# Performance work log

Measured on AMD Instinct MI355X. Metric: run time of the kernel, lower is better.

## Reference

```python
"""Hybrid decoder trunk: DEPTH layers, each a single adaLN-modulated mixer sub-layer with DeepNorm post-LayerNorm.

Each layer runs three causal token mixers in parallel on the same modulated, normalised input h:
  A) stick-breaking attention (8 heads x 64), strictly causal, no softmax, no positional encoding;
  B) HGRN2 gated linear recurrence with 128x128 state expansion (4 heads), chunkwise form, layer-wise forget-gate lower bound;
  C) short gated depthwise width-3 causal convolution (512 channels).
All branch inputs, per-branch SiLU gate paths and the three per-channel merge gates come from ONE combined input projection.
Each branch is projected to D_MODEL, the three are merged by sigmoid gates, then one output projection.
Residual: x <- LayerNorm(alpha * x + (1 + gate_c) * y), alpha = (2*DEPTH)^(1/4).

Inputs:  x (BATCH, SEQ, D_MODEL), c (BATCH, D_MODEL), per-layer parameters stacked on a leading DEPTH axis.
Output:  (BATCH, SEQ, D_MODEL).
"""
import jax
import jax.numpy as jnp
from jax import lax
import numpy as np

D_MODEL = 1024
BATCH = 8
SEQ = 2048
DEPTH = 2

SB_HEADS = 8
SB_HEAD_DIM = 64
SB_WIDTH = SB_HEADS * SB_HEAD_DIM
SB_BLOCK = 128
HG_HEADS = 4
HG_HEAD_DIM = 128
HG_WIDTH = HG_HEADS * HG_HEAD_DIM
HG_CHUNK = 64
CONV_WIDTH = 512
CONV_K = 3
N_BRANCH = 3
IN_COLS = 4 * SB_WIDTH + 4 * HG_WIDTH + 4 * CONV_WIDTH + N_BRANCH * D_MODEL
LN_EPS = 1e-5
RMS_EPS = 1e-6


def _standardize(x):
    """Parameter-free LayerNorm over the last axis, float32 statistics, returns float32."""
    xf = x.astype(jnp.float32)
    mu = jnp.mean(xf, axis=-1, keepdims=True)
    xc = xf - mu
    var = jnp.mean(xc * xc, axis=-1, keepdims=True)
    return xc * lax.rsqrt(var + LN_EPS)


def _stick_breaking(q, k, v):
    """q, k, v: (B, S, H, dh). Returns (B, S, H, dh) float32.
    A[t,s] = sigmoid(z_ts) * prod_{s<j<t} (1 - sigmoid(z_tj)), s < t, z = q.k / sqrt(dh)."""
    B, S, H, dh = q.shape
    scale = dh ** -0.5
    qf = q.astype(jnp.float32)
    kf = k.astype(jnp.float32)
    vf = v.astype(jnp.float32)
    outs = []
    for blk in range(S // SB_BLOCK):
        t0 = blk * SB_BLOCK
        t1 = t0 + SB_BLOCK
        z = jnp.einsum('bthd,bshd->bhts', qf[:, t0:t1], kf[:, :t1]) * scale
        mask = jnp.arange(t1)[None, :] < (t0 + jnp.arange(SB_BLOCK))[:, None]
        log_1m_beta = jnp.where(mask, -jax.nn.softplus(z), 0.0)
        log_surv = lax.cumsum(log_1m_beta, axis=3, reverse=True) - log_1m_beta
        a = jnp.where(mask, jnp.exp(jax.nn.log_sigmoid(z) + log_surv), 0.0)
        outs.append(jnp.einsum('bhts,bshd->bthd', a, vf[:, :t1]))
    return jnp.concatenate(outs, axis=1)


def _hgrn2(q, f_pre, i_in, lb):
    """q, f_pre: (B,S,H,dk); i_in: (B,S,H,dv); lb: (H,dk) lower bound.
    f = lb + (1-lb) sigmoid(f_pre); S_t = diag(f_t) S_{t-1} + (1-f_t) i_t^T; o_t = S_t^T q_t.
    Chunkwise: exact in-chunk decays, recurrent state carried across chunks. Returns (B,S,H,dv) float32."""
    B, S, H, dk = q.shape
    dv = i_in.shape[-1]
    n_chunks = S // HG_CHUNK
    f = lb + (1.0 - lb) * jax.nn.sigmoid(f_pre.astype(jnp.float32))
    k = 1.0 - f
    g = jnp.log(f)

    def to_chunks(a):
        return a.reshape(B, n_chunks, HG_CHUNK, H, a.shape[-1]).transpose(1, 0, 3, 2, 4)

    qc = to_chunks(q.astype(jnp.float32))
    kc = to_chunks(k)
    vc = to_chunks(i_in.astype(jnp.float32))
    bc = jnp.cumsum(to_chunks(g), axis=3)
    causal = jnp.tril(jnp.ones((HG_CHUNK, HG_CHUNK), dtype=bool))

    def step(state, inp):
        q_c, k_c, v_c, b_c = inp
        inter = jnp.einsum('bhtd,bhde->bhte', q_c * jnp.exp(b_c), state)
        diff = b_c[:, :, :, None, :] - b_c[:, :, None, :, :]
        decay = jnp.exp(jnp.where(causal[:, :, None], diff, -jnp.inf))
        scores = jnp.einsum('bhtsd,bhsd->bhts', q_c[:, :, :, None, :] * decay, k_c)
        intra = jnp.einsum('bhts,bhse->bhte', scores, v_c)
        b_end = b_c[:, :, -1, :]
        k_dec = k_c * jnp.exp(b_end[:, :, None, :] - b_c)
        new_state = jnp.exp(b_end)[..., None] * state + jnp.einsum('bhsd,bhse->bhde', k_dec, v_c)
        return new_state, inter + intra

    state0 = jnp.zeros((B, H, dk, dv), jnp.float32)
    _, o = lax.scan(step, state0, (qc, kc, vc, bc))
    return o.transpose(1, 0, 3, 2, 4).reshape(B, S, H, dv)


def _short_conv(u, w):
    """Causal depthwise conv over positions. u: (B,S,C), w: (K,C). y_t = sum_k w[k] u_{t-K+1+k}."""
    ch = u.shape[-1]
    return lax.conv_general_dilated(
        u, w[:, None, :].astype(u.dtype), window_strides=(1,), padding=[(CONV_K - 1, 0)],
        dimension_numbers=('NWC', 'WIO', 'NWC'), feature_group_count=ch)


def setup_inputs(seed: int = 0) -> dict:
    key = jax.random.key(seed)
    ks = jax.random.split(key, 12)
    beta = (8.0 * DEPTH) ** -0.25

    def nrm(k, shape, scale):
        return jax.random.normal(k, shape, jnp.float32) * scale

    return {
        "x": nrm(ks[0], (BATCH, SEQ, D_MODEL), 1.0),
        "c": nrm(ks[1], (BATCH, D_MODEL), 1.0),
        "w_mod": nrm(ks[2], (DEPTH, D_MODEL, 3 * D_MODEL), 0.2 * D_MODEL ** -0.5),
        "b_mod": nrm(ks[3], (DEPTH, 3 * D_MODEL), 0.01),
        "w_in": nrm(ks[4], (DEPTH, D_MODEL, IN_COLS), D_MODEL ** -0.5),
        "conv_w": nrm(ks[5], (DEPTH, CONV_K, CONV_WIDTH), CONV_K ** -0.5),
        "hgrn_norm_w": 1.0 + nrm(ks[6], (DEPTH, HG_HEAD_DIM), 0.02),
        "lower_bounds": nrm(ks[7], (DEPTH, HG_WIDTH), 0.1),
        "w_branch": nrm(ks[8], (DEPTH, N_BRANCH, SB_WIDTH, D_MODEL), beta * SB_WIDTH ** -0.5),
        "w_out": nrm(ks[9], (DEPTH, D_MODEL, D_MODEL), beta * D_MODEL ** -0.5),
        "ln_g": 1.0 + nrm(ks[10], (DEPTH, D_MODEL), 0.02),
        "ln_b": nrm(ks[11], (DEPTH, D_MODEL), 0.02),
    }


def reference(x, c, w_mod, b_mod, w_in, conv_w, hgrn_norm_w, lower_bounds, w_branch, w_out, ln_g, ln_b):
    B, S, D = x.shape
    dt = x.dtype
    alpha = (2.0 * DEPTH) ** 0.25
    p = jax.nn.softmax(lower_bounds.astype(jnp.float32), axis=0)
    lbs = jnp.cumsum(p, axis=0) - p[0:1]
    sizes = [SB_WIDTH] * 4 + [HG_WIDTH] * 4 + [CONV_WIDTH] * 4 + [D_MODEL] * N_BRANCH
    splits = np.cumsum(sizes[:-1]).tolist()

    for l in range(DEPTH):
        mod = (c @ w_mod[l] + b_mod[l])[:, None, :]
        shift, scale, gate = jnp.split(mod.astype(jnp.float32), 3, axis=-1)
        h = (_standardize(x) * (1.0 + scale) + shift).astype(dt)

        proj = h @ w_in[l]
        (q_a, k_a, v_a, z_a, q_b, f_b, i_b, z_b,
         pre_c, post_c, u_c, z_c, g_a, g_b, g_c) = jnp.split(proj, splits, axis=-1)

        o_a = _stick_breaking(q_a.reshape(B, S, SB_HEADS, SB_HEAD_DIM),
                              k_a.reshape(B, S, SB_HEADS, SB_HEAD_DIM),
                              v_a.reshape(B, S, SB_HEADS, SB_HEAD_DIM)).reshape(B, S, SB_WIDTH)
        y_a = (o_a * jax.nn.silu(z_a.astype(jnp.float32))).astype(dt)

        o_b = _hgrn2(jax.nn.silu(q_b).reshape(B, S, HG_HEADS, HG_HEAD_DIM),
                     f_b.reshape(B, S, HG_HEADS, HG_HEAD_DIM),
                     i_b.reshape(B, S, HG_HEADS, HG_HEAD_DIM),
                     lbs[l].reshape(HG_HEADS, HG_HEAD_DIM))
        o_b = o_b * lax.rsqrt(jnp.mean(o_b * o_b, axis=-1, keepdims=True) + RMS_EPS)
        o_b = (o_b * hgrn_norm_w[l].astype(jnp.float32)).reshape(B, S, HG_WIDTH)
        y_b = (o_b * jax.nn.silu(z_b.astype(jnp.float32))).astype(dt)

        y_c = post_c * _short_conv(pre_c * u_c, conv_w[l]) * jax.nn.silu(z_c)

        merged = (jax.nn.sigmoid(g_a) * (y_a @ w_branch[l, 0])
                  + jax.nn.sigmoid(g_b) * (y_b @ w_branch[l, 1])
                  + jax.nn.sigmoid(g_c) * (y_c.astype(dt) @ w_branch[l, 2]))
        y = (merged @ w_out[l]).astype(jnp.float32)

        r = alpha * x.astype(jnp.float32) + (1.0 + gate) * y
        x = (_standardize(r) * ln_g[l] + ln_b[l]).astype(dt)
    return x
```

## Files before the change

### kernel.hip

```cpp
#include <hip/hip_runtime.h>
#include <hip/hip_cooperative_groups.h>
#include <cstdio>
#include <cstdint>
namespace cg = cooperative_groups;

#define LAS __attribute__((address_space(3)))
typedef unsigned short bf16_t;
typedef short bf16x8 __attribute__((ext_vector_type(8)));
typedef short s16x4 __attribute__((ext_vector_type(4)));
typedef float f32x2 __attribute__((ext_vector_type(2)));
typedef float f32x4 __attribute__((ext_vector_type(4)));
typedef float f32x16 __attribute__((ext_vector_type(16)));
typedef unsigned u32x2 __attribute__((ext_vector_type(2)));
typedef unsigned u32x4 __attribute__((ext_vector_type(4)));

constexpr int D_MODEL = 1024, BATCH = 8, SEQ = 2048, DEPTH = 2, M_TOK = BATCH * SEQ;
constexpr int IN_COLS = 9216, MIX_COLS = 6144;
constexpr int PITCH = 7168;
constexpr size_t PITCHB = (size_t)PITCH * 2;
constexpr int C_QA = 0, C_KA = 512, C_VA = 1024, C_ZA = 1536, C_QB = 2048, C_FB = 2560, C_IB = 3072, C_ZB = 3584, C_PU = 4096  , C_PZ = 4608  , C_ZC = 5632  , C_H = 6144;
constexpr int C_MERGED = 4096;
constexpr float LN_EPS = 1e-5f, RMS_EPS = 1e-6f;
constexpr float LOG2E = 1.4426950408889634f;
constexpr float QSCALE = 0.125f * LOG2E;
// ... 233 lines not shown
                        f32x4 t0 = (f32x4){sigmoidf_(bf_lo(g.x)) * v0[0], sigmoidf_(bf_hi(g.x)) * v0[1], sigmoidf_(bf_lo(g.y)) * v0[2], sigmoidf_(bf_hi(g.y)) * v0[3]};
                        f32x4 t1 = (f32x4){sigmoidf_(bf_lo(g.z)) * v1[0], sigmoidf_(bf_hi(g.z)) * v1[1], sigmoidf_(bf_lo(g.w)) * v1[2], sigmoidf_(bf_hi(g.w)) * v1[3]};
                        if (j > 0) { const u32x4 tv = tq[m][bj];
                            t0 = t0 + (f32x4){bf_lo(tv.x), bf_hi(tv.x), bf_lo(tv.y), bf_hi(tv.y)}; t1 = t1 + (f32x4){bf_lo(tv.z), bf_hi(tv.z), bf_lo(tv.w), bf_hi(tv.w)}; }
                        u32x4 w; w.x = cvt_pk_bf16(t0[0], t0[1]); w.y = cvt_pk_bf16(t0[2], t0[3]); w.z = cvt_pk_bf16(t1[0], t1[1]); w.w = cvt_pk_bf16(t1[2], t1[3]);
                        if (j < 2) *(u32x4*)(rowp + toff + (cl0 + bj * 128) * 2) = w; else *(u32x4*)(rowp + moff + (cl0 + bj * 128) * 2) = w;
                    } }
            }
        }
    }
};
struct PanelStats {
    unsigned long long* xbuf;
    unsigned* cnt;
    float eps;
    __device__ __forceinline__ void run(const f32x4 (&v)[2][2][4][2], const pg8::Unit& u, int wr, int wc, int fr, int fq, LAS unsigned char* lds, int wid, int lane) const {
        LAS f32x2* Pt = (LAS f32x2*)lds;
        LAS f32x2* St = (LAS f32x2*)(lds + 8192);
#pragma unroll
        for (int ai = 0; ai < 2; ++ai)
#pragma unroll
            for (int m = 0; m < 4; ++m) {
                float s = 0.f;
#pragma unroll
                for (int bj = 0; bj < 2; ++bj)
#pragma unroll
                    for (int n = 0; n < 2; ++n) { const f32x4 x = v[ai][bj][m][n]; s += (x[0] + x[1]) + (x[2] + x[3]); }
                s += __shfl_xor(s, 16); s += __shfl_xor(s, 32);
                const float mw = s * (1.0f / 64.0f); float q = 0.f;
#pragma unroll
                for (int bj = 0; bj < 2; ++bj)
#pragma unroll
                    for (int n = 0; n < 2; ++n) { const f32x4 d = v[ai][bj][m][n] - mw; q += (d[0] * d[0] + d[1] * d[1]) + (d[2] * d[2] + d[3] * d[3]); }
                q += __shfl_xor(q, 16); q += __shfl_xor(q, 32);
                if (fq == 0) Pt[(ai * 128 + wr * 64 + m * 16 + fr) * 4 + wc] = (f32x2){mw, q};
            }
        __syncthreads();
        const int row = wid * 32 + (lane & 31);
        if (lane < 32) {
            const f32x2 a = Pt[row * 4 + 0], b = Pt[row * 4 + 1], c = Pt[row * 4 + 2], d = Pt[row * 4 + 3];
            const float mt = (a.x + b.x + c.x + d.x) * 0.25f;
            const float da = a.x - mt, db = b.x - mt, dc = c.x - mt, dd = d.x - mt;
            const float m2 = (a.y + b.y) + (c.y + d.y) + 64.0f * ((da * da + db * db) + (dc * dc + dd * dd));
            __hip_atomic_store(xbuf + ((size_t)(u.pm * 256 + row) * 4 + u.pn), ((unsigned long long)__float_as_uint(m2) << 32) | __float_as_uint(mt), __ATOMIC_RELAXED, __HIP_MEMORY_SCOPE_AGENT);
        }
        asm volatile("s_waitcnt vmcnt(0)" ::: "memory");
        if (lane == 0) __hip_atomic_fetch_add(cnt + 64 * u.pm, 1u, __ATOMIC_RELAXED, __HIP_MEMORY_SCOPE_AGENT);
        if (wid == 0) {
            unsigned sp = 0;
            while ((unsigned)__builtin_amdgcn_readfirstlane(__hip_atomic_load(cnt + 64 * u.pm, __ATOMIC_RELAXED, __HIP_MEMORY_SCOPE_AGENT)) < 32u) { __builtin_amdgcn_s_sleep(2); if (++sp > (1u << 24)) break; }
            __builtin_amdgcn_fence(__ATOMIC_ACQUIRE, "agent");
        }
        asm volatile("s_waitcnt vmcnt(0) lgkmcnt(0)" ::: "memory");
        __syncthreads();
        if (lane < 32) {
            const unsigned long long* slot = xbuf + (size_t)(u.pm * 256 + row) * 4; float mt[4], m2[4]; float ms = 0.f;
#pragma unroll
            for (int t = 0; t < 4; ++t) { const unsigned long long w = __hip_atomic_load(slot + t, __ATOMIC_RELAXED, __HIP_MEMORY_SCOPE_AGENT); mt[t] = __uint_as_float((unsigned)w); m2[t] = __uint_as_float((unsigned)(w >> 32)); ms += mt[t]; }
            const float mean = ms * 0.25f; float q = 0.f;
#pragma unroll
            for (int t = 0; t < 4; ++t) { const float dm = mt[t] - mean; q += m2[t] + 256.0f * dm * dm; }
            St[row] = (f32x2){mean, __builtin_amdgcn_rsqf(q * (1.0f / 1024.0f) + eps)};
        }
        __syncthreads();
    }
};
struct EpiP4F {
    static constexpr bool PERM = false, AFTER_DRAIN = true;
    const float* xprev; float* out; const float* gate; const float* lng; const float* lnb; const float* modn; bf16_t* ACT; PanelStats st1, st2;
    __device__ __forceinline__ void fused(f32x4 (&acc)[2][2][4][2], const pg8::Unit& u, int wr, int wc, int fr, int fq, LAS unsigned char* lds, int wid, int lane) const {
        const LAS f32x2* St = (const LAS f32x2*)(lds + 8192);
        const int row0 = u.pm * 256 + wr * 64 + fr, col0 = u.pn * 256 + wc * 32 + 4 * fq;
        const int bidx = (u.pm * 256) / SEQ;
        {
            const float* gp = gate + (size_t)bidx * 3072;
            f32x4 gv[2][2];
#pragma unroll
            for (int bj = 0; bj < 2; ++bj)
#pragma unroll
                for (int n = 0; n < 2; ++n) gv[bj][n] = *(const f32x4*)(gp + col0 + bj * 128 + n * 16) + 1.0f;
#pragma unroll
            for (int ai = 0; ai < 2; ++ai)
#pragma unroll
                for (int m = 0; m < 4; ++m) { const size_t off = (size_t)(row0 + ai * 128 + m * 16) * D_MODEL + col0;
#pragma unroll
                    for (int bj = 0; bj < 2; ++bj)
#pragma unroll
                        for (int n = 0; n < 2; ++n) { const f32x4 xv = *(const f32x4*)(xprev + off + bj * 128 + n * 16); acc[ai][bj][m][n] = xv * ALPHA + gv[bj][n] * acc[ai][bj][m][n]; }
                    asm volatile("" : "+v"(acc[ai][0][m][0]), "+v"(acc[ai][0][m][1]), "+v"(acc[ai][1][m][0]), "+v"(acc[ai][1][m][1]));
                    if (m & 1) asm volatile("" ::: "memory"); }
        }
        st1.run(acc, u, wr, wc, fr, fq, lds, wid, lane);
        {
            f32x4 lg[2][2], lb[2][2];
#pragma unroll
            for (int bj = 0; bj < 2; ++bj)
#pragma unroll
                for (int n = 0; n < 2; ++n) { lg[bj][n] = *(const f32x4*)(lng + col0 + bj * 128 + n * 16); lb[bj][n] = *(const f32x4*)(lnb + col0 + bj * 128 + n * 16); }
#pragma unroll
            for (int ai = 0; ai < 2; ++ai)
#pragma unroll
                for (int m = 0; m < 4; ++m) { const int r = ai * 128 + wr * 64 + m * 16 + fr; const f32x2 sr = St[r]; const size_t off = (size_t)(u.pm * 256 + r) * D_MODEL + col0;
#pragma unroll
                    for (int bj = 0; bj < 2; ++bj)
#pragma unroll
                        for (int n = 0; n < 2; ++n) { const f32x4 x1 = (acc[ai][bj][m][n] - sr.x) * sr.y * lg[bj][n] + lb[bj][n]; acc[ai][bj][m][n] = x1; *(f32x4*)(out + off + bj * 128 + n * 16) = x1; }
                    asm volatile("" : "+v"(acc[ai][0][m][0]), "+v"(acc[ai][0][m][1]), "+v"(acc[ai][1][m][0]), "+v"(acc[ai][1][m][1]));
                    asm volatile("" ::: "memory"); }
        }
        if (modn) {
            st2.run(acc, u, wr, wc, fr, fq, lds, wid, lane);
            const float* mp = modn + (size_t)bidx * 3072;
            f32x4 sc[2][2], sh[2][2];
#pragma unroll
            for (int bj = 0; bj < 2; ++bj)
#pragma unroll
                for (int n = 0; n < 2; ++n) { sh[bj][n] = *(const f32x4*)(mp + col0 + bj * 128 + n * 16); sc[bj][n] = *(const f32x4*)(mp + 1024 + col0 + bj * 128 + n * 16) + 1.0f; }
#pragma unroll
            for (int ai = 0; ai < 2; ++ai)
#pragma unroll
                for (int m = 0; m < 4; ++m) { const int r = ai * 128 + wr * 64 + m * 16 + fr; const f32x2 sr = St[r]; bf16_t* hp = ACT + (size_t)(u.pm * 256 + r) * PITCH + C_H + col0;
#pragma unroll
                    for (int bj = 0; bj < 2; ++bj)
#pragma unroll
                        for (int n = 0; n < 2; ++n) { const f32x4 hv = (acc[ai][bj][m][n] - sr.x) * sr.y * sc[bj][n] + sh[bj][n];
                            u32x2 w; w.x = cvt_pk_bf16(hv[0], hv[1]); w.y = cvt_pk_bf16(hv[2], hv[3]); *(u32x2*)(hp + bj * 128 + n * 16) = w; }
                    asm volatile("" ::: "memory"); }
        }
    }
};

__device__ __forceinline__ void transpose_item(const float* W, int N, bf16_t* WT, int ldw, LAS float* scr, int item, int lane, bool conv_perm = false) {
    const int nblk = N / 32, kb = item / nblk, nb = item % nblk, k0 = 64 * kb, n0 = 32 * nb;
    int d0 = n0;
    if (conv_perm && n0 >= 4096 && n0 < 6144) { const int g = (n0 - 4096) >> 9, ch0 = (n0 - 4096) & 511; d0 = 4096 + 256 * ((ch0 >> 7) + ((g & 1) ? 4 : 0)) + 128 * (g >> 1) + (ch0 & 127); }
    const int kr = lane >> 3, n4 = (lane & 7) * 4;
    f32x4 v[8];
#pragma unroll
    for (int i = 0; i < 8; ++i) v[i] = *(const f32x4*)(W + (size_t)(k0 + 8 * i + kr) * N + n0 + n4);
#pragma unroll
    for (int i = 0; i < 8; ++i) { LAS float* d = scr + (8 * i + kr) * 33 + n4; d[0] = v[i].x; d[1] = v[i].y; d[2] = v[i].z; d[3] = v[i].w; }
    asm volatile("s_waitcnt lgkmcnt(0)" ::: "memory");
    const int c = lane & 7;
#pragma unroll
    for (int j = 0; j < 4; ++j) { const int n = (lane >> 3) + 8 * j; const LAS float* s = scr + (8 * c) * 33 + n;
        u32x4 o; o.x = cvt_pk_bf16(s[0 * 33], s[1 * 33]); o.y = cvt_pk_bf16(s[2 * 33], s[3 * 33]); o.z = cvt_pk_bf16(s[4 * 33], s[5 * 33]); o.w = cvt_pk_bf16(s[6 * 33], s[7 * 33]);
        *(u32x4*)(WT + (size_t)(d0 + n) * ldw + k0 + 8 * c) = o; }
    asm volatile("s_waitcnt lgkmcnt(0)" ::: "memory");
}

__device__ __forceinline__ void row_standardize(f32x4 (&v)[4]) {
    float s = 0.f;
#pragma unroll
    for (int j = 0; j < 4; ++j) s += (v[j].x + v[j].y) + (v[j].z + v[j].w);
    const float mean = wave_sum(s) * (1.f / D_MODEL); float s2 = 0.f;
#pragma unroll
    for (int j = 0; j < 4; ++j) { v[j] = v[j] - mean; s2 += (v[j].x * v[j].x + v[j].y * v[j].y) + (v[j].z * v[j].z + v[j].w * v[j].w); }
    const float rstd = __builtin_amdgcn_rsqf(wave_sum(s2) * (1.f / D_MODEL) + LN_EPS);
#pragma unroll
    for (int j = 0; j < 4; ++j) v[j] = v[j] * rstd;
}
__device__ __forceinline__ void write_h_row(const f32x4 (&v)[4], const float* modb, bf16_t* hrow, int lane) {
#pragma unroll
    for (int j = 0; j < 4; ++j) { const int col = 4 * (lane + 64 * j);
        const f32x4 sh = *(const f32x4*)(modb + col), sc = *(const f32x4*)(modb + 1024 + col);
        const f32x4 h = v[j] * (sc + 1.0f) + sh;
        u32x2 w; w.x = cvt_pk_bf16(h.x, h.y); w.y = cvt_pk_bf16(h.z, h.w);
        *(u32x2*)(hrow + col) = w; }
}

typedef short v4i16_t __attribute__((ext_vector_type(4)));
__device__ __forceinline__ s16x4 vtr(const LAS bf16_t* p) { return __builtin_bit_cast(s16x4, __builtin_amdgcn_ds_read_tr16_b64_v4i16((LAS v4i16_t*)p)); }
constexpr float STICK_DEAD = -44.0f;
__device__ __forceinline__ void attn_unit(LAS unsigned char* lds, bf16_t* ACT, int b, int h, int qb) {
    const int tid = fresh_tid(), lane = tid & 63, r32 = lane & 31, hi = lane >> 5;
    const int wid = __builtin_amdgcn_readfirstlane(tid >> 6);
    bf16_t* base = ACT + (size_t)b * SEQ * PITCH;
    const int tq0 = qb * 256 + wid * 32, tq = tq0 + r32;
    LAS bf16_t* Kw = (LAS bf16_t*)(lds + wid * 9728);
    LAS bf16_t* Vw = Kw + 32 * 72;
    LAS float* stg = (LAS float*)(lds + wid * 9728);
    bf16x8 qr[4];
#pragma unroll
    for (int d0 = 0; d0 < 4; ++d0) qr[d0] = *(const bf16x8*)(base + (size_t)tq * PITCH + C_QA + h * 64 + d0 * 16 + hi * 8);
    f32x16 o0, o1;
#pragma unroll
    for (int r = 0; r < 16; ++r) { o0[r] = 0.f; o1[r] = 0.f; }
    float R = 0.f;
    const int srow = lane >> 3, sch = lane & 7;
    const bf16_t* kg = base + (size_t)srow * PITCH + C_KA + h * 64 + sch * 8;
    const bf16_t* vg = base + (size_t)srow * PITCH + C_VA + h * 64 + sch * 8;
    const LAS bf16_t* vb = Vw + (4 * hi + ((lane & 15) >> 2)) * 80 + 16 * ((lane >> 4) & 1) + 4 * (lane & 3);
    u32x4 kreg[4], vreg[4];
    int kb = tq0;
#pragma unroll
    for (int i = 0; i < 4; ++i) { kreg[i] = *(const u32x4*)(kg + (size_t)(kb + 8 * i) * PITCH); vreg[i] = *(const u32x4*)(vg + (size_t)(kb + 8 * i) * PITCH); }
    for (;;) {
#pragma unroll
        for (int i = 0; i < 4; ++i) { *(LAS u32x4*)(Kw + (srow + 8 * i) * 72 + sch * 8) = kreg[i]; *(LAS u32x4*)(Vw + (srow + 8 * i) * 80 + sch * 8) = vreg[i]; }
        const int kbn = kb - 32;
        if (kbn >= 0) {
#pragma unroll
            for (int i = 0; i < 4; ++i) { kreg[i] = *(const u32x4*)(kg + (size_t)(kbn + 8 * i) * PITCH); vreg[i] = *(const u32x4*)(vg + (size_t)(kbn + 8 * i) * PITCH); }
        }
        f32x16 p0;
#pragma unroll
        for (int r = 0; r < 16; ++r) p0[r] = 0.f;
#pragma unroll
        for (int d0 = 0; d0 < 4; ++d0) {
            const bf16x8 a0 = *(const LAS bf16x8*)(Kw + r32 * 72 + d0 * 16 + hi * 8);
            p0 = __builtin_amdgcn_mfma_f32_32x32x16_bf16(a0, qr[d0], p0, 0, 0, 0);
        }
        float x0[16];
        if (kb < tq0) {
#pragma unroll
            for (int r = 0; r < 16; ++r) { const float z = p0[r]; const float sp = fmaxf(z, 0.f) + lg2(1.0f + ex2(-fabsf(z))); x0[r] = sp; p0[r] = z - sp; }
        } else {
            const int kvl = kb + 4 * hi;
#pragma unroll
            for (int r = 0; r < 16; ++r) { const int kv = kvl + (r & 3) + 8 * (r >> 2);
                const float z = p0[r]; const float sp = fmaxf(z, 0.f) + lg2(1.0f + ex2(-fabsf(z))); const bool ok = kv < tq; x0[r] = ok ? sp : 0.f; p0[r] = ok ? z - sp : -INFINITY; }
        }
        float Gs[4], Gh1[4], Tt[4];
#pragma unroll
        for (int g = 0; g < 4; ++g) Gs[g] = (x0[4 * g] + x0[4 * g + 1]) + (x0[4 * g + 2] + x0[4 * g + 3]);
#pragma unroll
        for (int g = 0; g < 4; ++g) { auto rr = __builtin_amdgcn_permlane32_swap(__float_as_uint(Gs[g]), __float_as_uint(Gs[g]), false, false);
            Gh1[g] = __uint_as_float(rr[1]); Tt[g] = __uint_as_float(rr[0]) + __uint_as_float(rr[1]); }
        float run = R;
#pragma unroll
        for (int g = 3; g >= 0; --g) {
            const float off = hi ? run : run - Gh1[g];
            const int q4 = 4 * g;
            const float s3 = off, s2 = s3 - x0[q4 + 3], s1 = s2 - x0[q4 + 2], s0 = s1 - x0[q4 + 1];
            p0[q4 + 3] = ex2(p0[q4 + 3] + s3); p0[q4 + 2] = ex2(p0[q4 + 2] + s2); p0[q4 + 1] = ex2(p0[q4 + 1] + s1); p0[q4] = ex2(p0[q4] + s0);
            run -= Tt[g];
        }
        R = run;
#pragma unroll
        for (int s = 0; s < 2; ++s) {
            u32x4 w; const int r0 = 8 * s;
            w.x = cvt_pk_bf16(p0[r0], p0[r0 + 1]); w.y = cvt_pk_bf16(p0[r0 + 2], p0[r0 + 3]); w.z = cvt_pk_bf16(p0[r0 + 4], p0[r0 + 5]); w.w = cvt_pk_bf16(p0[r0 + 6], p0[r0 + 7]);
            const bf16x8 af = __builtin_bit_cast(bf16x8, w);
            { const s16x4 lo = vtr(vb + (16 * s) * 80), hh = vtr(vb + (16 * s + 8) * 80);
              const bf16x8 bfr = (bf16x8){lo[0], lo[1], lo[2], lo[3], hh[0], hh[1], hh[2], hh[3]};
              o0 = __builtin_amdgcn_mfma_f32_32x32x16_bf16(af, bfr, o0, 0, 0, 0); }
            { const s16x4 lo = vtr(vb + (16 * s) * 80 + 32), hh = vtr(vb + (16 * s + 8) * 80 + 32);
              const bf16x8 bfr = (bf16x8){lo[0], lo[1], lo[2], lo[3], hh[0], hh[1], hh[2], hh[3]};
              o1 = __builtin_amdgcn_mfma_f32_32x32x16_bf16(af, bfr, o1, 0, 0, 0); }
        }
        if (kbn < 0 || !__any(R > STICK_DEAD)) break;
        kb = kbn;
    }
#pragma unroll
    for (int r = 0; r < 16; ++r) { stg[crow(r, hi) * 68 + r32] = o0[r]; stg[crow(r, hi) * 68 + 32 + r32] = o1[r]; }
    asm volatile("s_waitcnt lgkmcnt(0)" ::: "memory");
#pragma unroll
    for (int i = 0; i < 4; ++i) { const int row = i * 8 + (lane >> 3), ch = lane & 7;
        const f32x4 a = *(const LAS f32x4*)(stg + row * 68 + ch * 8), c = *(const LAS f32x4*)(stg + row * 68 + ch * 8 + 4);
        bf16_t* zp = base + (size_t)(tq0 + row) * PITCH + C_ZA + h * 64 + ch * 8;
        const u32x4 z = *(const u32x4*)zp;
        u32x4 w; w.x = cvt_pk_bf16(a.x * bf_lo(z.x), a.y * bf_hi(z.x)); w.y = cvt_pk_bf16(a.z * bf_lo(z.y), a.w * bf_hi(z.y));
        w.z = cvt_pk_bf16(c.x * bf_lo(z.z), c.y * bf_hi(z.z)); w.w = cvt_pk_bf16(c.z * bf_lo(z.w), c.w * bf_hi(z.w));
        *(u32x4*)zp = w; }
    asm volatile("s_waitcnt lgkmcnt(0)" ::: "memory");
}

__device__ __forceinline__ float layer_lb(const float* lower_bounds, int l, int ch) {
    float mx = -INFINITY;
    for (int i = 0; i < DEPTH; ++i) mx = fmaxf(mx, lower_bounds[i * 512 + ch]);
    float den = 0.f, num = 0.f;
    for (int i = 0; i < DEPTH; ++i) { const float e = __expf(lower_bounds[i * 512 + ch] - mx); den += e; if (i >= 1 && i <= l) num += e; }
    return num / den;
}
template <int MODE>
__device__ __forceinline__ void hgrn_pass(LAS unsigned char* lds, bf16_t* ACT, const Params& P, int l, int bh, int c0, int nc) {
    const int tid = fresh_tid(), lane = tid & 63, r32 = lane & 31, hi = lane >> 5;
    const int wid = __builtin_amdgcn_readfirstlane(tid >> 6);
    LAS bf16_t* Q1 = (LAS bf16_t*)(lds);
    LAS bf16_t* Q2 = (LAS bf16_t*)(lds + 17408);
    LAS bf16_t* K2 = (LAS bf16_t*)(lds + 34816);
    LAS float*  OT = (LAS float*)(lds);
    LAS bf16_t* K3T = (LAS bf16_t*)(lds + 52224);
    LAS bf16_t* VT = (LAS bf16_t*)(lds + 70656);
    LAS bf16_t* Pm = (LAS bf16_t*)(lds + 89088);
    LAS bf16_t* ST = (LAS bf16_t*)(lds + 98304);
    LAS float* DEND = (LAS float*)(lds + 133120);
    LAS float* SCX = (LAS float*)(lds + 133632);
    const int d = tid & 127, part = tid >> 7, b = bh >> 2, h = bh & 3, grp = c0 / nc;
    const float lbv = layer_lb(P.lower_bounds, l, h * 128 + d);
    bf16_t* base = ACT + (size_t)b * SEQ * PITCH + h * 128;
    bf16_t* Ug = (bf16_t*)(P.ws + WS_U) + (size_t)bh * 8 * 16384;
    float* Dg = (float*)(P.ws + WS_DEND) + (size_t)bh * 8 * 128;
    const float* nw = P.hgrn_norm_w + l * 128;
    const int tb = wid & 1, eb = wid >> 1;
    bf16_t fin[16], qin[16], vin[16];
#pragma unroll
    for (int i = 0; i < 16; ++i) { const bf16_t* rp = base + (size_t)(c0 * 64 + 16 * part + i) * PITCH + d; fin[i] = rp[C_FB]; vin[i] = rp[C_IB]; if (MODE == 1) qin[i] = rp[C_QB]; }
    f32x16 sa[2];
#pragma unroll
    for (int r = 0; r < 16; ++r) { sa[0][r] = 0.f; sa[1][r] = 0.f; }
    float bsum = 0.f;
    if (MODE == 1) {
        for (int i = 0; i < 4; ++i) { const int idx = tid + 512 * i;
            const u32x4 v = (grp > 0) ? *(const u32x4*)(Ug + (size_t)(grp - 1) * 16384 + (idx >> 4) * 128 + (idx & 15) * 8) : (u32x4){0u, 0u, 0u, 0u};
            *(LAS u32x4*)(ST + (idx >> 4) * 136 + (idx & 15) * 8) = v; }
        __syncthreads();
#pragma unroll
        for (int i = 0; i < 2; ++i) { const int db = 2 * (wid & 1) + i;
#pragma unroll
            for (int g = 0; g < 4; ++g) { const u32x2 w = *(const LAS u32x2*)(ST + (32 * eb + r32) * 136 + 32 * db + 8 * g + 4 * hi);
                sa[i][4 * g] = bf_lo(w.x); sa[i][4 * g + 1] = bf_hi(w.x); sa[i][4 * g + 2] = bf_lo(w.y); sa[i][4 * g + 3] = bf_hi(w.y); } }
    }
    for (int ci = 0; ci < nc; ++ci) {
        const int c = c0 + ci;
        float g2[16], kk[16];
        float runb = 0.f;
#pragma unroll
        for (int i = 0; i < 16; ++i) { const float f = lbv + (1.0f - lbv) * sigmoidf_(bf2f(fin[i])); kk[i] = 1.0f - f; runb += lg2(f); g2[i] = runb; }
        SCX[part * 128 + d] = runb;
        __syncthreads();
        const float t0 = SCX[d], t1 = SCX[128 + d], t2 = SCX[256 + d], t3 = SCX[384 + d];
        const float offp = (part > 0 ? t0 : 0.f) + (part > 1 ? t1 : 0.f) + (part > 2 ? t2 : 0.f);
        const float cmid = t0 + t1, bend = (t0 + t1) + (t2 + t3);
        bsum += bend;
        if (part == 0) DEND[d] = ex2(bend);
        {
            unsigned k3w[8], vw[8];
#pragma unroll
            for (int i = 0; i < 16; i += 2) {
                const float B0 = offp + g2[i], B1 = offp + g2[i + 1];
                if (MODE == 1) {
                    const float q0 = bf2f(qin[i]), q1 = bf2f(qin[i + 1]);
                    const int t = 16 * part + i;
                    Q1[t * 136 + d] = (bf16_t)(cvt_pk_bf16(q0 * ex2(B0), 0.f) & 0xffffu); Q1[(t + 1) * 136 + d] = (bf16_t)(cvt_pk_bf16(q1 * ex2(B1), 0.f) & 0xffffu);
                    Q2[t * 136 + d] = (bf16_t)(cvt_pk_bf16(q0 * ex2(B0 - cmid), 0.f) & 0xffffu); Q2[(t + 1) * 136 + d] = (bf16_t)(cvt_pk_bf16(q1 * ex2(B1 - cmid), 0.f) & 0xffffu);
                    K2[t * 136 + d] = (bf16_t)(cvt_pk_bf16(kk[i] * ex2(cmid - B0), 0.f) & 0xffffu); K2[(t + 1) * 136 + d] = (bf16_t)(cvt_pk_bf16(kk[i + 1] * ex2(cmid - B1), 0.f) & 0xffffu);
                }
                k3w[i >> 1] = cvt_pk_bf16(kk[i] * ex2(bend - B0), kk[i + 1] * ex2(bend - B1));
                vw[i >> 1] = (unsigned)vin[i] | ((unsigned)vin[i + 1] << 16);
            }
            *(LAS u32x4*)(K3T + d * 72 + 16 * part) = (u32x4){k3w[0], k3w[1], k3w[2], k3w[3]}; *(LAS u32x4*)(K3T + d * 72 + 16 * part + 8) = (u32x4){k3w[4], k3w[5], k3w[6], k3w[7]};
            *(LAS u32x4*)(VT + d * 72 + 16 * part) = (u32x4){vw[0], vw[1], vw[2], vw[3]}; *(LAS u32x4*)(VT + d * 72 + 16 * part + 8) = (u32x4){vw[4], vw[5], vw[6], vw[7]};
        }
        if (ci + 1 < nc) {
#pragma unroll
            for (int i = 0; i < 16; ++i) { const bf16_t* rp = base + (size_t)((c + 1) * 64 + 16 * part + i) * PITCH + d; fin[i] = rp[C_FB]; vin[i] = rp[C_IB]; if (MODE == 1) qin[i] = rp[C_QB]; }
        }
        __syncthreads();
        if (MODE == 0) {
#pragma unroll
            for (int i = 0; i < 2; ++i) {
                const int db = 2 * (wid & 1) + i;
#pragma unroll
                for (int r = 0; r < 16; ++r) sa[i][r] *= DEND[32 * db + crow(r, hi)];
#pragma unroll
                for (int ks = 0; ks < 4; ++ks) {
                    const bf16x8 a = *(const LAS bf16x8*)(K3T + (32 * db + r32) * 72 + 16 * ks + 8 * hi);
                    const bf16x8 bb = *(const LAS bf16x8*)(VT + (32 * eb + r32) * 72 + 16 * ks + 8 * hi);
                    sa[i] = __builtin_amdgcn_mfma_f32_32x32x16_bf16(a, bb, sa[i], 0, 0, 0);
                }
            }
        } else {
            f32x16 o;
#pragma unroll
            for (int r = 0; r < 16; ++r) o[r] = 0.f;
            if (c > 0) {
#pragma unroll
                for (int ks = 0; ks < 8; ++ks) {
                    const bf16x8 a = *(const LAS bf16x8*)(Q1 + (32 * tb + r32) * 136 + 16 * ks + 8 * hi);
                    const bf16x8 bb = *(const LAS bf16x8*)(ST + (32 * eb + r32) * 136 + 16 * ks + 8 * hi);
                    o = __builtin_amdgcn_mfma_f32_32x32x16_bf16(a, bb, o, 0, 0, 0);
                }
            }
            if (wid < 4) {
                const int stb = wid & 1, ssb = wid >> 1;
                f32x16 sc;
#pragma unroll
                for (int r = 0; r < 16; ++r) sc[r] = 0.f;
                if (!(stb == 0 && ssb == 1)) {
#pragma unroll
                    for (int ks = 0; ks < 8; ++ks) {
                        const bf16x8 a = *(const LAS bf16x8*)(Q2 + (32 * stb + r32) * 136 + 16 * ks + 8 * hi);
                        const bf16x8 bb = *(const LAS bf16x8*)(K2 + (32 * ssb + r32) * 136 + 16 * ks + 8 * hi);
                        sc = __builtin_amdgcn_mfma_f32_32x32x16_bf16(a, bb, sc, 0, 0, 0);
                    }
                }
#pragma unroll
                for (int r = 0; r < 16; ++r) { const int t = 32 * stb + crow(r, hi), s = 32 * ssb + r32;
                    const float v = (s <= t) ? sc[r] : 0.f;
                    Pm[t * 72 + s] = (bf16_t)(cvt_pk_bf16(v, 0.f) & 0xffffu); }
            }
            __syncthreads();
            unsigned zz[8];
#pragma unroll
            for (int i = 0; i < 8; ++i) zz[i] = *(const unsigned*)(base + (size_t)(c * 64 + 8 * wid + i) * PITCH + C_ZB + 2 * lane);
#pragma unroll
            for (int ks = 0; ks < 4; ++ks) {
                const bf16x8 a = *(const LAS bf16x8*)(Pm + (32 * tb + r32) * 72 + 16 * ks + 8 * hi);
                const bf16x8 bb = *(const LAS bf16x8*)(VT + (32 * eb + r32) * 72 + 16 * ks + 8 * hi);
                o = __builtin_amdgcn_mfma_f32_32x32x16_bf16(a, bb, o, 0, 0, 0);
            }
#pragma unroll
            for (int r = 0; r < 16; ++r) OT[(32 * tb + crow(r, hi)) * 132 + 32 * eb + r32] = o[r];
            if (ci + 1 < nc) {
#pragma unroll
                for (int i = 0; i < 2; ++i) {
                    const int db = 2 * (wid & 1) + i;
#pragma unroll
                    for (int r = 0; r < 16; ++r) sa[i][r] *= DEND[32 * db + crow(r, hi)];
#pragma unroll
                    for (int ks = 0; ks < 4; ++ks) {
                        const bf16x8 a = *(const LAS bf16x8*)(K3T + (32 * db + r32) * 72 + 16 * ks + 8 * hi);
                        const bf16x8 bb = *(const LAS bf16x8*)(VT + (32 * eb + r32) * 72 + 16 * ks + 8 * hi);
                        sa[i] = __builtin_amdgcn_mfma_f32_32x32x16_bf16(a, bb, sa[i], 0, 0, 0);
                    }
#pragma unroll
                    for (int g = 0; g < 4; ++g) { u32x2 w; w.x = cvt_pk_bf16(sa[i][4 * g], sa[i][4 * g + 1]); w.y = cvt_pk_bf16(sa[i][4 * g + 2], sa[i][4 * g + 3]);
                        *(LAS u32x2*)(ST + (32 * eb + r32) * 136 + 32 * db + 8 * g + 4 * hi) = w; }
                }
            }
            __syncthreads();
            {
                const f32x2 nwv = *(const f32x2*)(nw + 2 * lane);
#pragma unroll
                for (int i = 0; i < 8; ++i) { const int t = 8 * wid + i;
                    const f32x2 v = *(const LAS f32x2*)(OT + t * 132 + 2 * lane);
                    const float ss = wave_sum(v.x * v.x + v.y * v.y);
                    const float rstd = __builtin_amdgcn_rsqf(ss * (1.0f / 128.0f) + RMS_EPS);
                    unsigned* zp = (unsigned*)(base + (size_t)(c * 64 + t) * PITCH + C_ZB + 2 * lane);
                    *zp = cvt_pk_bf16(v.x * rstd * nwv.x * bf_lo(zz[i]), v.y * rstd * nwv.y * bf_hi(zz[i])); }
            }
        }
    }
    if (MODE == 0) {
        __syncthreads();
#pragma unroll
        for (int i = 0; i < 2; ++i) { const int db = 2 * (wid & 1) + i;
#pragma unroll
            for (int g = 0; g < 4; ++g) { u32x2 w; w.x = cvt_pk_bf16(sa[i][4 * g], sa[i][4 * g + 1]); w.y = cvt_pk_bf16(sa[i][4 * g + 2], sa[i][4 * g + 3]);
                *(LAS u32x2*)(ST + (32 * eb + r32) * 136 + 32 * db + 8 * g + 4 * hi) = w; } }
        __syncthreads();
#pragma unroll
        for (int i = 0; i < 4; ++i) { const int idx = tid + 512 * i;
            *(u32x4*)(Ug + (size_t)grp * 16384 + (idx >> 4) * 128 + (idx & 15) * 8) = *(const LAS u32x4*)(ST + (idx >> 4) * 136 + (idx & 15) * 8); }
        if (part == 0) Dg[grp * 128 + d] = ex2(bsum);
    }
    __syncthreads();
}

__device__ __forceinline__ void unpack8(const u32x4 a, float (&o)[8]) {
    o[0] = bf_lo(a.x); o[1] = bf_hi(a.x); o[2] = bf_lo(a.y); o[3] = bf_hi(a.y); o[4] = bf_lo(a.z); o[5] = bf_hi(a.z); o[6] = bf_lo(a.w); o[7] = bf_hi(a.w);
}
__device__ __forceinline__ void conv_item(bf16_t* ACT, const float* cw, int item) {
    const int tid = fresh_tid(), cgp = tid & 63, sub = tid >> 6;
    const int m0 = item * 64 + sub * 8, ch = cgp * 8;
    float w0[8], w1[8], w2[8];
#pragma unroll
    for (int e = 0; e < 8; ++e) { w0[e] = cw[ch + e]; w1[e] = cw[512 + ch + e]; w2[e] = cw[1024 + ch + e]; }
    float p1[8], p2[8];
#pragma unroll
    for (int e = 0; e < 8; ++e) { p1[e] = 0.f; p2[e] = 0.f; }
    if ((m0 % SEQ) != 0) {
        unpack8(*(const u32x4*)(ACT + (size_t)(m0 - 2) * PITCH + C_PU + ch), p2);
        unpack8(*(const u32x4*)(ACT + (size_t)(m0 - 1) * PITCH + C_PU + ch), p1);
    }
    u32x4 pa[8], pzv[8];
#pragma unroll
    for (int i = 0; i < 8; ++i) { const bf16_t* rp = ACT + (size_t)(m0 + i) * PITCH + ch; pa[i] = *(const u32x4*)(rp + C_PU); pzv[i] = *(const u32x4*)(rp + C_PZ); }
#pragma unroll
    for (int i = 0; i < 8; ++i) {
        float pu[8], pz[8], y[8];
        unpack8(pa[i], pu); unpack8(pzv[i], pz);
#pragma unroll
        for (int e = 0; e < 8; ++e) { y[e] = pz[e] * (w0[e] * p2[e] + w1[e] * p1[e] + w2[e] * pu[e]); p2[e] = p1[e]; p1[e] = pu[e]; }
        u32x4 w; w.x = cvt_pk_bf16(y[0], y[1]); w.y = cvt_pk_bf16(y[2], y[3]); w.z = cvt_pk_bf16(y[4], y[5]); w.w = cvt_pk_bf16(y[6], y[7]);
        *(u32x4*)(ACT + (size_t)(m0 + i) * PITCH + C_ZC + ch) = w;
    }
}

__device__ __forceinline__ void convert_weights(const Params& P, int l, LAS unsigned char* lds, int gw, int NGW, int wid, int lane) {
    LAS float* scr = (LAS float*)(lds + wid * 16384);
    unsigned char* ws = P.ws;
    constexpr int I_IN = 16 * (IN_COLS / 32), I_B = 8 * 32, I_O = 16 * 32, I_L = I_IN + 3 * I_B + I_O;
    for (int it = gw; it < I_L; it += NGW) {
        int r = it;
        if (r < I_IN) { transpose_item(P.w_in + (size_t)l * 1024 * IN_COLS, IN_COLS, (bf16_t*)(ws + WS_WIN), 1024, scr, r, lane, true); continue; } r -= I_IN;
        if (r < 3 * I_B) { const int j = r / I_B; transpose_item(P.w_branch + (size_t)(l * 3 + j) * 512 * 1024, 1024, (bf16_t*)(ws + WS_WB) + (size_t)j * 1024 * 1024, 1024, scr, r % I_B, lane); continue; } r -= 3 * I_B;
        transpose_item(P.w_out + (size_t)l * 1024 * 1024, 1024, (bf16_t*)(ws + WS_WO), 1024, scr, r, lane);
    }
}

typedef const __attribute__((address_space(4))) Params* KParamsPtr;
#define XB_TMO      128
#define XB_XCNT(j)  (256  + 64 * (j))
#define XB_XSUB(j)  (1280 + 64 * (j))
#define XB_XGEN(j)  (2304 + 64 * (j))
#define XB_TOP      3328
#define XB_TOPGEN   3392
#define XCD_BAR_WORDS 3456
#define XB_SPIN_CAP (1u << 22)
__device__ __forceinline__ unsigned xb_ld(unsigned* p)              { return __hip_atomic_load(p, __ATOMIC_RELAXED, __HIP_MEMORY_SCOPE_AGENT); }
__device__ __forceinline__ unsigned xb_add(unsigned* p, unsigned v) { return __hip_atomic_fetch_add(p, v, __ATOMIC_RELAXED, __HIP_MEMORY_SCOPE_AGENT); }
__device__ __forceinline__ unsigned xb_xcc_id() { return (unsigned)__builtin_amdgcn_s_getreg((3 << 11) | 20) & 0xFu; }
#define XB_SPIN(cond, bar) do { unsigned _sp = 0; while (cond) { __builtin_amdgcn_s_sleep(1); \
    if ((++_sp & 255u) == 0u) { if (xb_ld(&(bar)[XB_TMO])) break; if (_sp > XB_SPIN_CAP) { atomicAdd(&(bar)[XB_TMO], 1u); break; } } } } while (0)
__device__ __forceinline__ void xcd_barrier_complete(unsigned* bar, unsigned x, unsigned& nloc, unsigned& nx) {
    const unsigned G = gridDim.x * gridDim.y * gridDim.z;
    unsigned sum, cnt, mine, sp = 0u;
    for (;;) {
        sum = 0u; cnt = 0u; mine = 0u;
#pragma unroll
        for (unsigned j = 0; j < 16; ++j) { const unsigned c = xb_ld(&bar[XB_XCNT(j)]); sum += c; cnt += (c > 0u) ? 1u : 0u; mine = (j == x) ? c : mine; }
        if (sum == G) break;
        __builtin_amdgcn_s_sleep(1);
        if ((++sp & 255u) == 0u) { if (xb_ld(&bar[XB_TMO])) break; if (sp > XB_SPIN_CAP) { atomicAdd(&bar[XB_TMO], 1u); break; } }
    }
    nloc = mine > 0u ? mine : 1u; nx = cnt > 0u ? cnt : 1u;
}
__device__ __forceinline__ void xcd_barrier(unsigned* bar, volatile LAS unsigned* st) {
    asm volatile("s_waitcnt vmcnt(0)" ::: "memory");
    __syncthreads();
    if (threadIdx.x == 0) {
        __builtin_amdgcn_s_waitcnt(0);
        const unsigned x = xb_xcc_id();
        unsigned nloc = st[0], nx = st[1];
        if (nloc == 0u) { xcd_barrier_complete(bar, x, nloc, nx); st[0] = nloc; st[1] = nx; }
        const unsigned old = xb_add(&bar[XB_XSUB(x)], 1u);
        const unsigned gen = old / nloc;
        if (old + 1u == (gen + 1u) * nloc) {
            __builtin_amdgcn_fence(__ATOMIC_RELEASE, "agent");
            asm volatile("s_waitcnt vmcnt(0)" ::: "memory");
            const unsigned og = xb_add(&bar[XB_TOP], 1u);
            const unsigned tg = og / nx;
            if (og + 1u == (tg + 1u) * nx) xb_add(&bar[XB_TOPGEN], 1u);
            else XB_SPIN(xb_ld(&bar[XB_TOPGEN]) == tg, bar);
            __builtin_amdgcn_fence(__ATOMIC_ACQUIRE, "agent");
            xb_add(&bar[XB_XGEN(x)], 1u);
            asm volatile("s_waitcnt vmcnt(0)" ::: "memory");
        } else {
            XB_SPIN(xb_ld(&bar[XB_XGEN(x)]) == gen, bar);
            __builtin_amdgcn_fence(__ATOMIC_ACQUIRE, "agent");
            asm volatile("s_waitcnt vmcnt(0)" ::: "memory");
        }
    }
    __syncthreads();
}
#define GRID_SYNC() do { asm volatile("s_waitcnt vmcnt(0) lgkmcnt(0)" ::: "memory"); __syncthreads(); grid.sync(); } while (0)
#define XBAR() do { KParamsPtr qb_ = (KParamsPtr)__builtin_amdgcn_kernarg_segment_ptr(); asm volatile("" : "+s"(qb_)); xcd_barrier((unsigned*)(qb_->ws + WS_CTL), (volatile LAS unsigned*)(lds + LDS_BYTES - 16)); } while (0)
#define PHASE_BEGIN() \
    Params P; { KParamsPtr q_ = (KParamsPtr)__builtin_amdgcn_kernarg_segment_ptr(); asm volatile("" : "+s"(q_)); \
        P.x = q_->x; P.c = q_->c; P.w_mod = q_->w_mod; P.b_mod = q_->b_mod; P.w_in = q_->w_in; P.conv_w = q_->conv_w; P.hgrn_norm_w = q_->hgrn_norm_w; P.lower_bounds = q_->lower_bounds; \
        P.w_branch = q_->w_branch; P.w_out = q_->w_out; P.ln_g = q_->ln_g; P.ln_b = q_->ln_b; P.out = q_->out; P.ws = q_->ws; } \
    int bx = blockIdx.x; asm volatile("" : "+s"(bx)); \
    const int G = gridDim.x; \
    const int vcu = (G % 8 == 0) ? (bx % 8) * (G / 8) + bx / 8 : bx; \
    unsigned char* const ws = P.ws; \
    float* const modp = (float*)(ws + WS_MOD); \
    bf16_t* const ACT = (bf16_t*)(ws + WS_ACT); \
    (void)vcu; (void)modp; (void)ACT;
#define WAVE_IDS() \
    const int tid = fresh_tid(), lane = tid & 63, wid = __builtin_amdgcn_readfirstlane(tid >> 6); \
    const int gw = vcu * 8 + wid, NGW = G * 8; (void)lane; (void)gw; (void)NGW;

__global__ void __launch_bounds__(NTHREADS, 2) fwd_megakernel(Params Pk) {
    extern __shared__ __attribute__((aligned(16))) unsigned char lds_raw[];
    LAS unsigned char* lds = (LAS unsigned char*)lds_raw;
    cg::grid_group grid = cg::this_grid();
    if (__builtin_expect(gridDim.y == 4242u, 0)) GRID_SYNC();
    if (threadIdx.x < 4) ((LAS unsigned*)(lds + LDS_BYTES - 16))[threadIdx.x] = 0u;
    __syncthreads();
    if (threadIdx.x == 0) { KParamsPtr q0_ = (KParamsPtr)__builtin_amdgcn_kernarg_segment_ptr(); (void)xb_add(&((unsigned*)(q0_->ws + WS_CTL))[XB_XCNT(xb_xcc_id())], 1u); }

    {
        PHASE_BEGIN(); WAVE_IDS();
        float* modpart = (float*)(ws + WS_MODP);
        LAS float* red = (LAS float*)lds;
        for (int u = bx; u < DEPTH * 192; u += G) {
            const int l = u / 192, r = u % 192, n = (r >> 2) * 64 + lane, kq = r & 3;
            float accb[8];
#pragma unroll
            for (int b = 0; b < 8; ++b) accb[b] = 0.f;
            const float* wp = P.w_mod + ((size_t)l * 1024 + 256 * kq + 32 * wid) * 3072 + n;
            const float* cp = P.c + 256 * kq + 32 * wid;
#pragma unroll 16
            for (int k = 0; k < 32; ++k) { const float wv = wp[(size_t)k * 3072];
#pragma unroll
                for (int b = 0; b < 8; ++b) accb[b] += cp[b * 1024 + k] * wv; }
            __syncthreads();
#pragma unroll
            for (int b = 0; b < 8; ++b) red[(wid * 8 + b) * 64 + lane] = accb[b];
            __syncthreads();
            { const int b = wid; float sacc = 0.f;
#pragma unroll
              for (int w = 0; w < 8; ++w) sacc += red[(w * 8 + b) * 64 + lane];
              modpart[(((size_t)kq * DEPTH + l) * 8 + b) * 3072 + n] = sacc; }
        }
        __syncthreads();
        convert_weights(P, 0, lds, gw, NGW, wid, lane);
    }
    XBAR();
    {
        PHASE_BEGIN(); WAVE_IDS();
        const float* modpart = (const float*)(ws + WS_MODP);
        for (int i = bx * NTHREADS + tid; i < DEPTH * 8 * 3072; i += G * NTHREADS) {
            const int l = i / (8 * 3072), n = i % 3072;
            float v = P.b_mod[l * 3072 + n];
#pragma unroll
            for (int kq = 0; kq < 4; ++kq) v += modpart[(size_t)kq * DEPTH * 8 * 3072 + i];
            modp[i] = v;
        }
        LAS float* ms = (LAS float*)lds;
        for (int rg = bx; rg < M_TOK / 64; rg += G) {
            const int b = (rg * 64) / SEQ;
            __syncthreads();
            { const int i4 = tid * 4; f32x4 v = *(const f32x4*)(P.b_mod + i4);
#pragma unroll
              for (int kq = 0; kq < 4; ++kq) v = v + *(const f32x4*)(modpart + ((size_t)kq * DEPTH * 8 + b) * 3072 + i4);
              *(LAS f32x4*)(ms + i4) = v; }
            __syncthreads();
#pragma unroll
            for (int it = 0; it < 2; ++it) {
                f32x4 v[4][4];
#pragma unroll
                for (int q = 0; q < 4; ++q) { const int m = rg * 64 + wid * 8 + it * 4 + q;
#pragma unroll
                    for (int j = 0; j < 4; ++j) v[q][j] = *(const f32x4*)(P.x + (size_t)m * D_MODEL + 4 * (lane + 64 * j)); }
#pragma unroll
                for (int q = 0; q < 4; ++q) { const int m = rg * 64 + wid * 8 + it * 4 + q;
                    row_standardize(v[q]);
                    bf16_t* hrow = ACT + (size_t)m * PITCH + C_H;
#pragma unroll
                    for (int j = 0; j < 4; ++j) { const int col = 4 * (lane + 64 * j);
                        const f32x4 sh = *(const LAS f32x4*)(ms + col), sc = *(const LAS f32x4*)(ms + 1024 + col);
                        const f32x4 hv = v[q][j] * (sc + 1.0f) + sh;
                        u32x2 w; w.x = cvt_pk_bf16(hv.x, hv.y); w.y = cvt_pk_bf16(hv.z, hv.w);
                        *(u32x2*)(hrow + col) = w; } }
            }
        }
    }
    XBAR();

    for (int l = 0; l < DEPTH; ++l) {
        {
            PHASE_BEGIN();
            SchedP1 S{(const char*)ACT + C_H * 2, (const char*)(ws + WS_WIN), G, vcu};
            EpiP1 E{ACT};
            pg8::gemm_phase<EpiP1, SchedP1>(lds, (unsigned)PITCHB, 2048u, S, E);
        }
        XBAR();
        {
            PHASE_BEGIN();
            for (int u = bx; u < 256; u += G) hgrn_pass<0>(lds, ACT, P, l, u >> 3, (u & 7) * 4, 4);
        }
        {
            PHASE_BEGIN();
            for (int k = bx; k < 256; k += G) {
                __syncthreads(); attn_unit(lds, ACT, (k & 63) >> 3, k & 7, 7 - (k >> 6));
                const int a2 = 511 - k;
                __syncthreads(); attn_unit(lds, ACT, (a2 & 63) >> 3, a2 & 7, 7 - (a2 >> 6));
            }
            for (int ci = bx; ci < 256; ci += G) conv_item(ACT, P.conv_w + (size_t)l * 3 * 512, ci);
        }
        XBAR();
        {
            PHASE_BEGIN();
            const int tid2 = fresh_tid();
            for (int g = bx * NTHREADS + tid2; g < 32 * 4096; g += G * NTHREADS) {
                const int bh = g >> 12, rem = g & 4095, dg = rem & 31;
                bf16_t* up = (bf16_t*)(ws + WS_U) + (size_t)bh * 8 * 16384 + (rem >> 5) * 128 + dg * 4;
                const float* dp = (const float*)(ws + WS_DEND) + (size_t)bh * 8 * 128 + dg * 4;
                f32x4 S = (f32x4){0.f, 0.f, 0.f, 0.f};
                u32x2 uu[8]; f32x4 dd[8];
#pragma unroll
                for (int k = 0; k < 8; ++k) { uu[k] = *(const u32x2*)(up + (size_t)k * 16384); dd[k] = *(const f32x4*)(dp + k * 128); }
#pragma unroll
                for (int k = 0; k < 8; ++k) {
                    S = dd[k] * S + (f32x4){bf_lo(uu[k].x), bf_hi(uu[k].x), bf_lo(uu[k].y), bf_hi(uu[k].y)};
                    u32x2 w; w.x = cvt_pk_bf16(S[0], S[1]); w.y = cvt_pk_bf16(S[2], S[3]);
                    *(u32x2*)(up + (size_t)k * 16384) = w; }
            }
        }
        XBAR();
        {
            PHASE_BEGIN();
            for (int u = bx; u < 256; u += G) hgrn_pass<1>(lds, ACT, P, l, u >> 3, (u & 7) * 4, 4);
        }
        XBAR();
        {
            PHASE_BEGIN();
            SchedP3 S{(const char*)ACT, (const char*)(ws + WS_WIN) + (size_t)MIX_COLS * 2048, (const char*)(ws + WS_WB), G, vcu};
            EpiP3 E{(unsigned char*)ACT};
            pg8::gemm_phase<EpiP3, SchedP3>(lds, (unsigned)PITCHB, 2048u, S, E);
        }
        XBAR();
        {
            PHASE_BEGIN(); WAVE_IDS();
            SchedP4 S{(const char*)ACT, (const char*)(ws + WS_WO), G, vcu};
            unsigned* pc = (unsigned*)(ws + WS_CTL + CTL_PANEL);
            unsigned long long* xb = (unsigned long long*)(ws + WS_X);
            const bool more = (l + 1 < DEPTH);
            PanelStats st1{xb + (size_t)(2 * l) * 65536, pc + (2 * l) * 4096, LN_EPS};
            PanelStats st2{xb + (size_t)(2 * l + 1) * 65536, pc + (2 * l + 1) * 4096, LN_EPS};
            EpiP4F E{l == 0 ? P.x : P.out, P.out, modp + (size_t)l * 8 * 3072 + 2048, P.ln_g + l * 1024, P.ln_b + l * 1024, more ? modp + (size_t)(l + 1) * 8 * 3072 : nullptr, ACT, st1, st2};
            pg8::gemm_phase<EpiP4F, SchedP4>(lds, (unsigned)PITCHB, 2048u, S, E);
            if (more) { __syncthreads(); convert_weights(P, l + 1, lds, gw, NGW, wid, lane); }
        }
        if (l + 1 < DEPTH) XBAR();
    }
}

extern "C" void kernel_launch(void* const* d_in, const int* in_sizes, int n_in, void* d_out, int out_size, void* d_ws, size_t ws_size, hipStream_t stream) {
    static int grid_blocks = 0;
    if (grid_blocks == 0) {
        if (n_in != 12 || out_size != M_TOK * D_MODEL || ws_size < WS_END) { fprintf(stderr, "kernel_launch: unexpected shapes (n_in %d, out %d, ws %zu < %zu)\n", n_in, out_size, ws_size, (size_t)WS_END); grid_blocks = -1; return; }
        int dev = 0, cus = 0, per_cu = 0;
        hipGetDevice(&dev);
        hipDeviceGetAttribute(&cus, hipDeviceAttributeMultiprocessorCount, dev);
        hipFuncSetAttribute((const void*)fwd_megakernel, hipFuncAttributeMaxDynamicSharedMemorySize, LDS_BYTES);
        hipOccupancyMaxActiveBlocksPerMultiprocessor(&per_cu, (const void*)fwd_megakernel, NTHREADS, LDS_BYTES);
        (void)hipGetLastError();
        if (per_cu < 1) per_cu = 1;
        grid_blocks = cus > 256 ? 256 : cus;
        if (grid_blocks != 256) fprintf(stderr, "kernel_launch: %d CUs reported; this kernel is laid out for 256 workgroups\n", cus);
        if (grid_blocks <= 0) grid_blocks = 256;
    }
    if (grid_blocks < 0) return;
    (void)hipMemsetAsync((char*)d_ws + WS_CTL, 0, CTL_BYTES, stream);
    Params p{};
    p.x = (const float*)d_in[0]; p.c = (const float*)d_in[1]; p.w_mod = (const float*)d_in[2]; p.b_mod = (const float*)d_in[3]; p.w_in = (const float*)d_in[4];
    p.conv_w = (const float*)d_in[5]; p.hgrn_norm_w = (const float*)d_in[6]; p.lower_bounds = (const float*)d_in[7]; p.w_branch = (const float*)d_in[8];
    p.w_out = (const float*)d_in[9]; p.ln_g = (const float*)d_in[10]; p.ln_b = (const float*)d_in[11]; p.out = (float*)d_out; p.ws = (unsigned char*)d_ws;
    void* args[] = {&p};
    hipError_t e = hipLaunchCooperativeKernel((const void*)fwd_megakernel, dim3(grid_blocks), dim3(NTHREADS), args, LDS_BYTES, stream);
    if (e != hipSuccess) fprintf(stderr, "cooperative launch failed: %s (grid %d)\n", hipGetErrorString(e), grid_blocks);
}
```

Before: 1.219 ms.

## Fold HGRN2 cross-group state scan into second pass, dropping a grid barrier phase

Removes the standalone grid-wide phase that sequentially combined per-group chunk states and its grid barrier. Instead, each hgrn_pass<1> unit recomputes its incoming state by scanning all preceding group states with their decay factors directly in registers before staging them in LDS. This saves one cooperative barrier and a read-modify-write of the state buffer, at the cost of redundant prefix work (up to 7 group loads per unit) inside the second pass. Rounding also changes slightly because the prefix is accumulated in fp32 and never rounded to bf16 between groups.

Result: no change. 1.195 ms (-1.9%).

```diff
diff --git a/kernel.hip b/kernel.hip
--- a/kernel.hip
+++ b/kernel.hip
@@ -559,9 +559,24 @@
     for (int r = 0; r < 16; ++r) { sa[0][r] = 0.f; sa[1][r] = 0.f; }
     float bsum = 0.f;
     if (MODE == 1) {
+        const int d8 = (tid & 15) * 8;
+        f32x4 Sp[4][2];
+#pragma unroll
+        for (int i = 0; i < 4; ++i) { Sp[i][0] = (f32x4){0.f, 0.f, 0.f, 0.f}; Sp[i][1] = (f32x4){0.f, 0.f, 0.f, 0.f}; }
+        for (int k = 0; k < grp; ++k) {
+            const f32x4 da = *(const f32x4*)(Dg + k * 128 + d8), db = *(const f32x4*)(Dg + k * 128 + d8 + 4);
+            u32x4 uv[4];
+#pragma unroll
+            for (int i = 0; i < 4; ++i) { const int idx = tid + 512 * i; uv[i] = *(const u32x4*)(Ug + (size_t)k * 16384 + (idx >> 4) * 128 + d8); }
+#pragma unroll
+            for (int i = 0; i < 4; ++i) {
+                Sp[i][0] = da * Sp[i][0] + (f32x4){bf_lo(uv[i].x), bf_hi(uv[i].x), bf_lo(uv[i].y), bf_hi(uv[i].y)};
+                Sp[i][1] = db * Sp[i][1] + (f32x4){bf_lo(uv[i].z), bf_hi(uv[i].z), bf_lo(uv[i].w), bf_hi(uv[i].w)}; }
+        }
+#pragma unroll
         for (int i = 0; i < 4; ++i) { const int idx = tid + 512 * i;
-            const u32x4 v = (grp > 0) ? *(const u32x4*)(Ug + (size_t)(grp - 1) * 16384 + (idx >> 4) * 128 + (idx & 15) * 8) : (u32x4){0u, 0u, 0u, 0u};
-            *(LAS u32x4*)(ST + (idx >> 4) * 136 + (idx & 15) * 8) = v; }
+            u32x4 v; v.x = cvt_pk_bf16(Sp[i][0][0], Sp[i][0][1]); v.y = cvt_pk_bf16(Sp[i][0][2], Sp[i][0][3]); v.z = cvt_pk_bf16(Sp[i][1][0], Sp[i][1][1]); v.w = cvt_pk_bf16(Sp[i][1][2], Sp[i][1][3]);
+            *(LAS u32x4*)(ST + (idx >> 4) * 136 + d8) = v; }
         __syncthreads();
 #pragma unroll
         for (int i = 0; i < 2; ++i) { const int db = 2 * (wid & 1) + i;
@@ -922,25 +937,6 @@
         XBAR();
         {
             PHASE_BEGIN();
-            const int tid2 = fresh_tid();
-            for (int g = bx * NTHREADS + tid2; g < 32 * 4096; g += G * NTHREADS) {
-                const int bh = g >> 12, rem = g & 4095, dg = rem & 31;
-                bf16_t* up = (bf16_t*)(ws + WS_U) + (size_t)bh * 8 * 16384 + (rem >> 5) * 128 + dg * 4;
-                const float* dp = (const float*)(ws + WS_DEND) + (size_t)bh * 8 * 128 + dg * 4;
-                f32x4 S = (f32x4){0.f, 0.f, 0.f, 0.f};
-                u32x2 uu[8]; f32x4 dd[8];
-#pragma unroll
-                for (int k = 0; k < 8; ++k) { uu[k] = *(const u32x2*)(up + (size_t)k * 16384); dd[k] = *(const f32x4*)(dp + k * 128); }
-#pragma unroll
-                for (int k = 0; k < 8; ++k) {
-                    S = dd[k] * S + (f32x4){bf_lo(uu[k].x), bf_hi(uu[k].x), bf_lo(uu[k].y), bf_hi(uu[k].y)};
-                    u32x2 w; w.x = cvt_pk_bf16(S[0], S[1]); w.y = cvt_pk_bf16(S[2], S[3]);
-                    *(u32x2*)(up + (size_t)k * 16384) = w; }
-            }
-        }
-        XBAR();
-        {
-            PHASE_BEGIN();
             for (int u = bx; u < 256; u += G) hgrn_pass<1>(lds, ACT, P, l, u >> 3, (u & 7) * 4, 4);
         }
         XBAR();
```
